# Kernel optimization log

Hardware: AMD Instinct MI355X
Metric: run time of the kernel (lower is better)

## Reference

```python
"""One layer of a hybrid streaming-encoder trunk with parallel head groups (Hymba-style).

Inputs:
  x : (BATCH, SEQ, D_MODEL) float32 residual stream
  c : (BATCH, D_MODEL) float32 per-sequence conditioning vector
  per-layer parameters stacked on a leading DEPTH axis
Output:
  (BATCH, SEQ, D_MODEL) float32

Layer l:
  (shift1, scale1, gate1, shift2, scale2, gate2) = silu(c) @ W_ada + b_ada
  h = RMSNorm(x) * (1 + scale1) + shift1
  z = h @ W_in  -> columns partitioned into [q | k | v | forget logits | conv GLU input]
  head group A (forgetting attention): per-head QK-RMSNorm, logits q.k/sqrt(d) + F[t] - F[s],
      F = cumsum(log sigmoid(w_f.x + b_f)), frame-causal mask, swept in 128-query blocks
  head group B (Conformer conv module): GLU -> causal depthwise conv (width 31)
      -> LayerNorm over channels -> swish
  each group output RMS-normalised with a learned per-channel gain (beta), concatenated,
  projected once by W_out (which also serves as the conv module's final pointwise projection)
  x = x + gate1 * out
  h = RMSNorm(x) * (1 + scale2) + shift2
  x = x + gate2 * (relu(h @ W1) ** 2 @ W2)
"""
import jax, jax.numpy as jnp
from jax import lax

D_MODEL = 1024
BATCH = 2
SEQ = 16384
DEPTH = 1

CHUNK = 64
Q_BLOCK = 2 * CHUNK
ATTN_WIDTH = D_MODEL // 2
CONV_WIDTH = D_MODEL - ATTN_WIDTH
HEAD_DIM = 64
N_HEADS = ATTN_WIDTH // HEAD_DIM
CONV_KERNEL = 31
D_FF = 4 * D_MODEL
IN_WIDTH = 3 * ATTN_WIDTH + N_HEADS + 2 * CONV_WIDTH
EPS = 1e-6


def _rmsnorm(x, g):
    xf = x.astype(jnp.float32)
    y = xf * lax.rsqrt(jnp.mean(xf * xf, axis=-1, keepdims=True) + EPS)
    return (y * g.astype(jnp.float32)).astype(x.dtype)


def _layernorm(x, g, b):
    xf = x.astype(jnp.float32)
    mu = jnp.mean(xf, axis=-1, keepdims=True)
    var = jnp.mean(jnp.square(xf - mu), axis=-1, keepdims=True)
    y = (xf - mu) * lax.rsqrt(var + EPS)
    return (y * g.astype(jnp.float32) + b.astype(jnp.float32)).astype(x.dtype)


def _fox_attention(q, k, v, log_f):
    """Forgetting attention. q,k,v: (B,S,H,Dh); log_f: (B,S,H) float32. Returns (B,S,H*Dh)."""
    B, S, H, Dh = q.shape
    nb = S // Q_BLOCK
    F = jnp.cumsum(log_f, axis=1).transpose(0, 2, 1)
    qh = q.transpose(0, 2, 1, 3)
    kh = k.transpose(0, 2, 1, 3)
    vh = v.transpose(0, 2, 1, 3)
    q_blocks = qh.reshape(B, H, nb, Q_BLOCK, Dh).transpose(2, 0, 1, 3, 4)
    F_blocks = F.reshape(B, H, nb, Q_BLOCK).transpose(2, 0, 1, 3)
    k_pos = jnp.arange(S)
    scale = HEAD_DIM ** -0.5

    def block(args):
        qb, Fb, i = args
        logits = jnp.einsum('bhqd,bhkd->bhqk', qb, kh).astype(jnp.float32) * scale
        logits = logits + Fb[..., None] - F[:, :, None, :]
        q_pos = i * Q_BLOCK + jnp.arange(Q_BLOCK)
        mask = k_pos[None, :] <= q_pos[:, None]
        logits = jnp.where(mask[None, None], logits, -jnp.inf)
        p = jax.nn.softmax(logits, axis=-1)
        return jnp.einsum('bhqk,bhkd->bhqd', p.astype(vh.dtype), vh)

    out = lax.map(block, (q_blocks, F_blocks, jnp.arange(nb)))
    return out.transpose(1, 0, 3, 2, 4).reshape(B, S, H * Dh)


def _causal_depthwise_conv(u, w, b):
    """u: (B,S,C); w: (K,C); b: (C,). Left-padded depthwise convolution over positions."""
    K, C = w.shape
    u_pad = jnp.pad(u, ((0, 0), (K - 1, 0), (0, 0)))
    y = lax.conv_general_dilated(u_pad, w[:, None, :], window_strides=(1,), padding='VALID',
                                 dimension_numbers=('NWC', 'WIO', 'NWC'),
                                 feature_group_count=C)
    return y + b


def setup_inputs(seed: int = 0) -> dict:
    key = jax.random.key(seed)
    ks = jax.random.split(key, 20)
    f32 = jnp.float32
    L, D, A, Cw, H = DEPTH, D_MODEL, ATTN_WIDTH, CONV_WIDTH, N_HEADS
    nrm = lambda k, shape, s: jax.random.normal(k, shape, f32) * s
    return {
        "x": jax.random.normal(ks[0], (BATCH, SEQ, D), f32),
        "c": jax.random.normal(ks[1], (BATCH, D), f32),
        "w_ada": nrm(ks[2], (L, D, 6 * D), 0.5 * D ** -0.5),
        "b_ada": nrm(ks[3], (L, 6 * D), 0.02),
        "norm1_g": 1.0 + nrm(ks[4], (L, D), 0.02),
        "w_in": nrm(ks[5], (L, D, IN_WIDTH), D ** -0.5),
        "q_norm_g": 1.0 + nrm(ks[6], (L, HEAD_DIM), 0.02),
        "k_norm_g": 1.0 + nrm(ks[7], (L, HEAD_DIM), 0.02),
        "b_f": jax.random.uniform(ks[8], (L, H), f32, minval=1.0, maxval=6.0),
        "conv_w": nrm(ks[9], (L, CONV_KERNEL, Cw), CONV_KERNEL ** -0.5),
        "conv_b": nrm(ks[10], (L, Cw), 0.02),
        "conv_ln_g": 1.0 + nrm(ks[11], (L, Cw), 0.02),
        "conv_ln_b": nrm(ks[12], (L, Cw), 0.02),
        "beta_attn": 1.0 + nrm(ks[13], (L, A), 0.02),
        "beta_conv": 1.0 + nrm(ks[14], (L, Cw), 0.02),
        "w_out": nrm(ks[15], (L, D, D), D ** -0.5),
        "norm2_g": 1.0 + nrm(ks[16], (L, D), 0.02),
        "w_ff1": nrm(ks[17], (L, D, D_FF), D ** -0.5),
        "w_ff2": nrm(ks[18], (L, D_FF, D), D_FF ** -0.5),
    }


def reference(x, c, w_ada, b_ada, norm1_g, w_in, q_norm_g, k_norm_g, b_f, conv_w, conv_b,
              conv_ln_g, conv_ln_b, beta_attn, beta_conv, w_out, norm2_g, w_ff1, w_ff2):
    B, S, D = x.shape
    A, H = ATTN_WIDTH, N_HEADS
    split_pts = [A, 2 * A, 3 * A, 3 * A + H]
    for l in range(DEPTH):
        mod = jax.nn.silu(c) @ w_ada[l] + b_ada[l]
        sh1, sc1, g1, sh2, sc2, g2 = [m[:, None, :] for m in jnp.split(mod, 6, axis=-1)]

        h = _rmsnorm(x, norm1_g[l]) * (1 + sc1) + sh1
        z = h @ w_in[l]
        q, k, v, fg, conv_in = jnp.split(z, split_pts, axis=-1)

        q = _rmsnorm(q.reshape(B, S, H, HEAD_DIM), q_norm_g[l])
        k = _rmsnorm(k.reshape(B, S, H, HEAD_DIM), k_norm_g[l])
        v = v.reshape(B, S, H, HEAD_DIM)
        log_f = jax.nn.log_sigmoid(fg.astype(jnp.float32) + b_f[l].astype(jnp.float32))
        attn = _fox_attention(q, k, v, log_f)

        a_lin, a_gate = jnp.split(conv_in, 2, axis=-1)
        u = a_lin * jax.nn.sigmoid(a_gate)
        u = _causal_depthwise_conv(u, conv_w[l], conv_b[l])
        u = jax.nn.silu(_layernorm(u, conv_ln_g[l], conv_ln_b[l]))

        merged = jnp.concatenate([_rmsnorm(attn, beta_attn[l]), _rmsnorm(u, beta_conv[l])], axis=-1)
        x = x + g1 * (merged @ w_out[l])

        h = _rmsnorm(x, norm2_g[l]) * (1 + sc2) + sh2
        x = x + g2 * (jnp.square(jax.nn.relu(h @ w_ff1[l])) @ w_ff2[l])
    return x
```

## Files before the change

### kernel.hip

```cpp
#include <hip/hip_runtime.h>
#include <hip/hip_cooperative_groups.h>
#include <cstdio>
#include <cstdint>
namespace pg8 {
#define PG8_LAS __attribute__((address_space(3)))
typedef unsigned short bf16_t;
typedef short bf16x8 __attribute__((ext_vector_type(8)));
typedef float f32x4 __attribute__((ext_vector_type(4)));
typedef unsigned u32x4 __attribute__((ext_vector_type(4)));
constexpr int BM = 256, BK = 64, HALF = 128, HTB = HALF * BK * 2  , STAGE_BYTES = 8 * HTB, NXCD = 8, WGM = 8;

__host__ __device__ __forceinline__ int lds_byte(int r, int c) { const int st = (r >> 4) * 2 + (c >> 5), rr = r & 15, cc = c & 31, ob = rr * 64 + cc * 2; return st * 1024 + (ob ^ (((ob >> 9) & 1) << 5)); }
__host__ __device__ __forceinline__ void stage_rc(int b, int& R, int& C) { const int st = b / 1024, sb = b % 1024, swz = sb ^ (((sb >> 9) & 1) << 5); R = (st >> 1) * 16 + swz / 64; C = (st & 1) * 32 + (swz % 64) / 2; }
__host__ __device__ __forceinline__ int perm32(int rho) { const int n = rho >> 4, i = rho & 15; return 8 * (i >> 2) + 4 * n + (i & 3); }

struct Unit { int pm, pn; };
struct Gemm { const bf16_t* A; const bf16_t* Bt; int M, N, K; };

struct StaticOrder {
    int nM, nN, nwg, G, c;
    __host__ __device__ void init(int M, int N, int G_, int c_) { nM = M / BM; nN = N / BM; nwg = nM * nN; G = G_; c = c_; }
    __host__ __device__ bool next(int i, Unit& u) const {
        const long L = (long)i * G + c; if (L >= nwg) return false;
        int wgid = (int)L; { const int q = nwg / NXCD, r = nwg % NXCD, xcd = wgid % NXCD, off = wgid / NXCD; wgid = (xcd < r ? xcd * (q + 1) : r * (q + 1) + (xcd - r) * q) + off; }
// ... 37 lines not shown
#pragma unroll
                for (int n = 0; n < 2; ++n) gv[bj][n] = (which < 2) ? *(const f32x4*)(g + 32 * bj + 8 * fq + 4 * n) * sc : (f32x4){1.f, 1.f, 1.f, 1.f};
#pragma unroll
            for (int ai = 0; ai < 2; ++ai)
#pragma unroll
                for (int m = 0; m < 4; ++m) {
                    float r = 1.f;
                    if (which < 2) { float s = 0.f;
#pragma unroll
                        for (int bj = 0; bj < 2; ++bj)
#pragma unroll
                            for (int n = 0; n < 2; ++n) { const f32x4 x = acc[ai][bj][m][n]; s += (x[0] * x[0] + x[1] * x[1]) + (x[2] * x[2] + x[3] * x[3]); }
                        s += __shfl_xor(s, 16); s += __shfl_xor(s, 32);
                        r = 1.0f / sqrtf(s * (1.0f / 64.0f) + eps); }
                    bf16_t* rowp = base + (size_t)(row0 + ai * HALF + m * 16) * 512;
#pragma unroll
                    for (int bj = 0; bj < 2; ++bj) { const f32x4 v0 = acc[ai][bj][m][0] * gv[bj][0] * r, v1 = acc[ai][bj][m][1] * gv[bj][1] * r;
                        u32x4 w; w.x = cvt_pk_bf16(v0[0], v0[1]); w.y = cvt_pk_bf16(v0[2], v0[3]); w.z = cvt_pk_bf16(v1[0], v1[1]); w.w = cvt_pk_bf16(v1[2], v1[3]);
                        *(u32x4*)(rowp + 32 * bj) = w; } }
        } else {
            bf16_t* base = U + (u.pn - 6) * 128 + 32 * wc + 8 * fq;
#pragma unroll
            for (int ai = 0; ai < 2; ++ai)
#pragma unroll
                for (int m = 0; m < 4; ++m) { float o[8];
#pragma unroll
                    for (int n = 0; n < 2; ++n)
#pragma unroll
                        for (int e = 0; e < 4; ++e) { const float lin = acc[ai][0][m][n][e], gt = acc[ai][1][m][n][e];
                            o[4 * n + e] = lin * __builtin_amdgcn_rcpf(1.0f + __builtin_amdgcn_exp2f(-1.4426950408889634f * gt)); }
                    u32x4 w; w.x = cvt_pk_bf16(o[0], o[1]); w.y = cvt_pk_bf16(o[2], o[3]); w.z = cvt_pk_bf16(o[4], o[5]); w.w = cvt_pk_bf16(o[6], o[7]);
                    *(u32x4*)(base + (size_t)(row0 + ai * HALF + m * 16) * 512) = w; }
        }
    }
};
struct EpiRes {
    static constexpr bool PERM = false, AFTER_DRAIN = false;
    const float* base; float* out; const float* gate; int gate_ld, rows_per_batch, ldc;
    __device__ __forceinline__ void operator()(const f32x4 (&acc)[2][2][4][2], const Unit& u, int wr, int wc, int fr, int fq) const {
        const int row0 = u.pm * BM + wr * 64 + fr, col0 = u.pn * BM + wc * 32 + 4 * fq;
        const float* gp = gate + (size_t)((u.pm * BM) / rows_per_batch) * gate_ld + col0;
        f32x4 gv[2][2];
#pragma unroll
        for (int bj = 0; bj < 2; ++bj)
#pragma unroll
            for (int n = 0; n < 2; ++n) gv[bj][n] = *(const f32x4*)(gp + bj * HALF + n * 16);
#pragma unroll
        for (int ai = 0; ai < 2; ++ai)
#pragma unroll
            for (int m = 0; m < 4; ++m) { const size_t off = (size_t)(row0 + ai * HALF + m * 16) * ldc + col0;
#pragma unroll
                for (int bj = 0; bj < 2; ++bj)
#pragma unroll
                    for (int n = 0; n < 2; ++n) { const f32x4 bs = *(const f32x4*)(base + off + bj * HALF + n * 16);
                        *(f32x4*)(out + off + bj * HALF + n * 16) = bs + gv[bj][n] * acc[ai][bj][m][n]; }
                if (m & 1) asm volatile("" ::: "memory"); }
    }
};

template <class Epi, class Sched, bool ALIGN_EPI = false, bool SP2 = false>
__device__ __forceinline__ void gemm_phase(PG8_LAS unsigned char* lds, const Gemm g, const Sched& S, const Epi& E) {
    int tid_ = threadIdx.x; asm volatile("" : "+v"(tid_));
    const int tid = tid_, wid = __builtin_amdgcn_readfirstlane(tid >> 6), lane = tid & 63, wr = wid >> 2, wc = wid & 3, fr = lane & 15, fq = lane >> 4;
    const int K = g.K, nt = K / BK;
    unsigned voffA[2], voffB[2];
#pragma unroll
// ... 319 lines not shown
  #undef MX3
  #undef GAPA
  #undef GAPB
  #undef EX
  #undef VRD
  #undef KRD
  #undef STEP
  #undef ENDW
  {auto rr=__builtin_amdgcn_permlane32_swap(__float_as_uint(l_reg),__float_as_uint(l_reg),false,false);l_reg=__uint_as_float(rr[0])+__uint_as_float(rr[1]);}
  if(hi==0)wsf[32+r32]=l_reg;asm volatile("s_waitcnt lgkmcnt(0)":::"memory");
  float rli[16];
  #pragma unroll
  for(int r=0;r<16;++r)rli[r]=__builtin_amdgcn_rcpf(wsf[32+crow(r,hi)]);
  bf16*Ow=O+(rowbase+q0+wid*QBLK)*DM+h*D;
  { bf16*stg=(bf16*)(shm+LDS_OST)+wid*2048;
    #pragma unroll
    for(int r=0;r<16;++r){const int orow=crow(r,hi);
      #pragma unroll
      for(int d0=0;d0<2;++d0)stg[orow*64+d0*32+r32]=__float2bfloat16(o[d0][r]*rli[r]);}
    asm volatile("s_waitcnt lgkmcnt(0)":::"memory");
    #pragma unroll
    for(int i=0;i<4;++i){const int row=i*8+(lane>>3),ch=lane&7; const u32x4 v=*(const u32x4*)(stg+row*64+ch*8); ATTN_STORE16(Ow+(long)row*DM+ch*8,v);} }
  asm volatile("s_waitcnt lgkmcnt(0)\n\ts_barrier":::"memory");
  #undef DMA_K
  #undef DMA_V
  #undef CMASK
  #undef START
  #undef RESC
  #undef ROT
  #undef CINIT
}
constexpr int ATTN_LDS_BYTES=LDS_TOTAL;
struct AttnTensors { const bf16* Q; const bf16* K; const bf16* V; bf16* O; };
constexpr float SKIP_LOG2=64.f;
__device__ __forceinline__ void f2_prepass(char*lds,const float*LOGFseq,float*F2g,int*t0row){
  typedef __attribute__((address_space(3))) float* ldsf_ptr; typedef __attribute__((address_space(3))) double* ldsd_ptr;
  int tid_=threadIdx.x; asm volatile("":"+v"(tid_)); const int tid=tid_; const f32x4_t*src=(const f32x4_t*)(LOGFseq+tid*32);
  f32x4_t v[8];
  #pragma unroll
  for(int k=0;k<8;++k)v[k]=src[k];
  double tot=0.0;
  #pragma unroll
  for(int k=0;k<8;++k){tot+=(double)v[k][0];tot+=(double)v[k][1];tot+=(double)v[k][2];tot+=(double)v[k][3];}
  const ldsd_ptr sc=(ldsd_ptr)((__attribute__((address_space(3))) char*)lds);
  sc[tid]=tot; __syncthreads();
  for(int off=1;off<512;off<<=1){ const double a=(tid>=off)?sc[tid-off]:0.0; __syncthreads(); sc[tid]+=a; __syncthreads(); }
  double run=sc[tid]-tot;
  const ldsf_ptr Fall=(ldsf_ptr)((__attribute__((address_space(3))) char*)lds+LDS_F); const ldsf_ptr Fw=Fall+tid*32;
  #pragma unroll
  for(int k=0;k<8;++k){ f32x4_t o4;
    run+=(double)v[k][0];o4[0]=(float)(run*1.4426950408889634);run+=(double)v[k][1];o4[1]=(float)(run*1.4426950408889634);
    run+=(double)v[k][2];o4[2]=(float)(run*1.4426950408889634);run+=(double)v[k][3];o4[3]=(float)(run*1.4426950408889634);
    *(__attribute__((address_space(3))) f32x4_t*)(Fw+4*k)=o4; *(f32x4_t*)(F2g+tid*32+4*k)=o4; }
  __syncthreads();
  if(tid<NQB){ const int qb=tid; const float ref=Fall[256*qb]+SKIP_LOG2; int lo=0,hi=4*qb;
    while(lo<hi){ const int mid=(lo+hi)>>1; if(Fall[64*mid+63]<=ref)hi=mid; else lo=mid+1; }
    t0row[qb]=lo&~1; }
  __syncthreads();
}
constexpr int N_EXTRA=BATCH*SEQ/32;
template<int THRL=8,class Extra> __device__ __forceinline__ void attn_phase(char*lds,const AttnTensors&T,const float*F2g,const int*t0tab,unsigned*qctr,volatile __attribute__((address_space(3))) unsigned*bc,const Extra&extra){
  typedef __attribute__((address_space(3))) float* ldsf_ptr;
  for(;;){
    int tid_=threadIdx.x; asm volatile("":"+v"(tid_)); const int tid=tid_;
    if(tid==0)bc[0]=__hip_atomic_fetch_add(qctr,1u,__ATOMIC_RELAXED,__HIP_MEMORY_SCOPE_AGENT);
    __syncthreads();
    const int idx=__builtin_amdgcn_readfirstlane((int)bc[0]);
    if(idx>=BATCH*NHEAD*NQB+N_EXTRA)break;
    if(idx>=BATCH*NHEAD*NQB){ extra(idx-BATCH*NHEAD*NQB); continue; }
    const int qb=NQB-1-idx/(BATCH*NHEAD),bh=idx%(BATCH*NHEAD);
    const int ts=__builtin_amdgcn_readfirstlane(t0tab[bh*NQB+qb]);
    const ldsf_ptr Fall=(ldsf_ptr)((__attribute__((address_space(3))) char*)lds+LDS_F); const float*Fg=F2g+(size_t)bh*SEQ;
    for(int i=64*ts+4*tid;i<256*(qb+1);i+=2048)*(__attribute__((address_space(3))) f32x4_t*)(Fall+i)=*(const f32x4_t*)(Fg+i);
    __syncthreads();
    attn_unit<THRL>(bh/NHEAD,bh%NHEAD,qb,ts,T.Q,T.K,T.V,T.O,lds);
  }
}
#undef SBAR
#undef WAIT_BAR
}
namespace cg = cooperative_groups;
constexpr int NWAVES = 8;
constexpr int BATCH = 2, T = 16384, D = 1024, H = 8, HD = 64, FF = 4096, AW = 512, CWD = 512, CK = 31;
constexpr int M = BATCH * T;
constexpr int NIN = 2560;
constexpr int W_IN_LD = 3 * AW + H + 2 * CWD;
constexpr float EPS = 1e-6f;
constexpr size_t MiB = 1u << 20;
constexpr size_t WS_CTL = 0, CTL_ZERO_BYTES = 65536;
constexpr int CW_QCTR = 64, CW_BAR = 4096;
constexpr size_t WS_F2 = 27 * MiB, WS_T0 = 28 * MiB;
constexpr size_t WS_GQK = 1 * MiB + 65536;
constexpr size_t WS_MOD = 1 * MiB;
constexpr size_t WS_WIN = 2 * MiB, WS_WO = 8 * MiB, WS_W1 = 10 * MiB, WS_W2 = 18 * MiB;
constexpr size_t WS_LOGF = 26 * MiB;
constexpr size_t WS_QO = 32 * MiB, WS_K = 64 * MiB, WS_V = 96 * MiB, WS_U = 128 * MiB;
constexpr size_t WS_MG = 160 * MiB;
constexpr size_t WS_H = 32 * MiB;
constexpr size_t WS_XN = 288 * MiB;
constexpr size_t WS_END = 352 * MiB;
constexpr int RING_OFF = 0, RING_BYTES = 131072;
constexpr int MISC_OFF = 149504;
constexpr int LDS_BYTES = 150016;
static_assert(attn_body::ATTN_LDS_BYTES <= MISC_OFF && CW_BAR * 4 + 3456 * 4 <= (int)CTL_ZERO_BYTES && pg8::STAGE_BYTES <= LDS_BYTES, "LDS map");

#define GAS __attribute__((address_space(1)))
#define LAS __attribute__((address_space(3)))
typedef unsigned short bf16;
typedef unsigned v4u __attribute__((ext_vector_type(4)));
typedef float f32x4 __attribute__((ext_vector_type(4)));
#define LDS_WAIT() asm volatile("s_waitcnt lgkmcnt(0)" ::: "memory")
__device__ __forceinline__ unsigned f2bf(float f) { unsigned u = __builtin_bit_cast(unsigned, f); return (u + 0x7fffu + ((u >> 16) & 1u)) >> 16; }
__device__ __forceinline__ unsigned pk2(float lo, float hi) { return f2bf(lo) | (f2bf(hi) << 16); }
__device__ __forceinline__ float bflo(unsigned w) { return __builtin_bit_cast(float, w << 16); }
__device__ __forceinline__ float bfhi(unsigned w) { return __builtin_bit_cast(float, w & 0xffff0000u); }

#define RLX_AGENT __ATOMIC_RELAXED, __HIP_MEMORY_SCOPE_AGENT
#define XB_TMO      128
#define XB_XCNT(j)  (256  + 64 * (j))
#define XB_XSUB(j)  (1280 + 64 * (j))
#define XB_XGEN(j)  (2304 + 64 * (j))
#define XB_TOP      3328
#define XB_TOPGEN   3392
#define XCD_BAR_WORDS 3456
#define XB_SPIN_CAP (1u << 18)

__device__ __forceinline__ unsigned xb_ld(unsigned* p)              { return __hip_atomic_load(p, __ATOMIC_RELAXED, __HIP_MEMORY_SCOPE_AGENT); }
__device__ __forceinline__ unsigned xb_add(unsigned* p, unsigned v) { return __hip_atomic_fetch_add(p, v, __ATOMIC_RELAXED, __HIP_MEMORY_SCOPE_AGENT); }
__device__ __forceinline__ unsigned xb_xcc_id() { return (unsigned)__builtin_amdgcn_s_getreg((3 << 11) | 20) & 0xFu; }
#define XB_SPIN(cond, bar) do { unsigned _sp = 0; while (cond) { __builtin_amdgcn_s_sleep(1); \
    if ((++_sp & 255u) == 0u) { if (xb_ld(&(bar)[XB_TMO])) break; if (_sp > XB_SPIN_CAP) { atomicAdd(&(bar)[XB_TMO], 1u); break; } } } } while (0)

struct XcdBarrier {
// ... 28 lines not shown
        __builtin_amdgcn_s_waitcnt(0);
        unsigned nloc = b.st[0], nx = b.st[1];
        if (nloc == 0u) { xcd_barrier_complete(bar, b.x, nloc, nx); b.st[0] = nloc; b.st[1] = nx; }
        const unsigned old = xb_add(&bar[XB_XSUB(b.x)], 1u);
        const unsigned gen = old / nloc;
        if (old + 1u == (gen + 1u) * nloc) {
            __builtin_amdgcn_fence(__ATOMIC_RELEASE, "agent");
            asm volatile("s_waitcnt vmcnt(0)" ::: "memory");
            const unsigned og = xb_add(&bar[XB_TOP], 1u);
            const unsigned tg = og / nx;
            if (og + 1u == (tg + 1u) * nx) xb_add(&bar[XB_TOPGEN], 1u);
            else XB_SPIN(xb_ld(&bar[XB_TOPGEN]) == tg, bar);
            __builtin_amdgcn_fence(__ATOMIC_ACQUIRE, "agent");
            xb_add(&bar[XB_XGEN(b.x)], 1u);
            asm volatile("s_waitcnt vmcnt(0)" ::: "memory");
        } else {
            XB_SPIN(xb_ld(&bar[XB_XGEN(b.x)]) == gen, bar);
            __builtin_amdgcn_fence(__ATOMIC_ACQUIRE, "agent");
            asm volatile("s_waitcnt vmcnt(0)" ::: "memory");
        }
    }
    __syncthreads();
}

struct Frame {
    LAS unsigned char* lds;
    int tid, lane, wave, vcu, G;
};
__device__ __forceinline__ float wave_sum(float v) {
#pragma unroll
    for (int o = 1; o < 64; o <<= 1) v += __shfl_xor(v, o);
    return v;
}
__device__ __forceinline__ void p0_transpose_blk(const float* W, int ldw, int k0, int src0, bf16* WT, int K, int dst0, LAS float* scr, int lane) {
#pragma unroll 8
    for (int i = 0; i < 32; ++i) { const int kk = 2 * i + (lane >> 5); scr[kk * 33 + (lane & 31)] = W[(size_t)(k0 + kk) * ldw + src0 + (lane & 31)]; }
    LDS_WAIT(); asm volatile("" ::: "memory");
    const int c = lane & 7;
#pragma unroll
    for (int j = 0; j < 4; ++j) { const int n = (lane >> 3) + 8 * j; const LAS float* s = scr + (8 * c) * 33 + n;
        v4u o; o.x = pk2(s[0 * 33], s[1 * 33]); o.y = pk2(s[2 * 33], s[3 * 33]); o.z = pk2(s[4 * 33], s[5 * 33]); o.w = pk2(s[6 * 33], s[7 * 33]);
        *(GAS v4u*)(WT + (size_t)(dst0 + n) * K + k0 + 8 * c) = o; }
    LDS_WAIT(); asm volatile("" ::: "memory");
}
__device__ __forceinline__ void p0a_phase(Frame& F, const float* w_in, const float* w_out, const float* w1, const float* w2, const float* c, const float* w_ada, const float* b_ada,
                                          bf16* Win_t, bf16* Wo_t, bf16* W1_t, bf16* W2_t, float* mod) {
    LAS float* scr = (LAS float*)(F.lds + RING_OFF + F.wave * 16384);
    LAS float* sl = (LAS float*)(F.lds + RING_OFF + 8 * 16384);
    for (int i = F.tid; i < BATCH * D; i += NWAVES * 64) { const float cv = c[i]; sl[i] = cv / (1.0f + __expf(-cv)); }
    __syncthreads();
    const int gw = F.vcu * NWAVES + F.wave, NGW = F.G * NWAVES;
    constexpr int I_ADA = 6 * D / 8;
    constexpr int I_IN = (D / 64) * (NIN / 32), I_O = (D / 64) * (D / 32), I_1 = (D / 64) * (FF / 32), I_2 = (FF / 64) * (D / 32);
    constexpr int NITEMS = I_IN + I_O + I_1 + I_2 + I_ADA;
    for (int it = gw; it < NITEMS; it += NGW) {
        int r = it;
        if (r < I_IN) { const int kb = r / (NIN / 32), nb = r % (NIN / 32); int src;
            if (nb < 48) { const int tile = nb >> 3, wb = nb & 7; src = tile * 256 + (wb & 3) * 64 + (wb >> 2) * 32; }
            else { const int cb = nb - 48, ct = cb >> 3, wb = cb & 7; src = 3 * AW + H + (wb >> 2) * CWD + ct * 128 + 32 * (wb & 3); }
            p0_transpose_blk(w_in, W_IN_LD, 64 * kb, src, Win_t, D, 32 * nb, scr, F.lane); continue; } r -= I_IN;
        if (r < I_O) { p0_transpose_blk(w_out, D, 64 * (r / (D / 32)), 32 * (r % (D / 32)), Wo_t, D, 32 * (r % (D / 32)), scr, F.lane); continue; } r -= I_O;
        if (r < I_1) { p0_transpose_blk(w1, FF, 64 * (r / (FF / 32)), 32 * (r % (FF / 32)), W1_t, D, 32 * (r % (FF / 32)), scr, F.lane); continue; } r -= I_1;
        if (r < I_2) { p0_transpose_blk(w2, D, 64 * (r / (D / 32)), 32 * (r % (D / 32)), W2_t, FF, 32 * (r % (D / 32)), scr, F.lane); continue; } r -= I_2;
        {
            const int ke = F.lane >> 3, n = r * 8 + (F.lane & 7); float a0 = 0.f, a1 = 0.f;
#pragma unroll 16
            for (int k = ke * 128; k < ke * 128 + 128; ++k) { const float w = w_ada[(size_t)k * (6 * D) + n]; a0 += sl[k] * w; a1 += sl[D + k] * w; }
            a0 += __shfl_xor(a0, 8); a0 += __shfl_xor(a0, 16); a0 += __shfl_xor(a0, 32); a1 += __shfl_xor(a1, 8); a1 += __shfl_xor(a1, 16); a1 += __shfl_xor(a1, 32);
            if (F.lane < 8) { const float bb = b_ada[n]; mod[n] = a0 + bb; mod[6 * D + n] = a1 + bb; }
        }
    }
}
template <bool FG>
__device__ __forceinline__ void norm_rows_phase(Frame& F, const float* xin, const float* g, const float* sh, const float* sc  , bf16* XN,
                                                const float* w_in, const float* b_f, float* logf) {
    const int gw = F.vcu * NWAVES + F.wave, NGW = F.G * NWAVES;
    LAS float* wf = (LAS float*)(F.lds + RING_OFF);
    if (FG) {
        for (int k = F.tid; k < D; k += NWAVES * 64) { const f32x4* s = (const f32x4*)(w_in + (size_t)k * W_IN_LD + 3 * AW); const f32x4 a = s[0], b = s[1];
            wf[0 * D + k] = a[0]; wf[1 * D + k] = a[1]; wf[2 * D + k] = a[2]; wf[3 * D + k] = a[3]; wf[4 * D + k] = b[0]; wf[5 * D + k] = b[1]; wf[6 * D + k] = b[2]; wf[7 * D + k] = b[3]; }
        __syncthreads();
    }
#pragma unroll 1
    for (int b = 0; b < BATCH; ++b) {
        f32x4 av[4], sv[4];
#pragma unroll
        for (int j = 0; j < 4; ++j) { const int c0 = 4 * F.lane + 256 * j; const f32x4 gg = *(const f32x4*)(g + c0), s1 = *(const f32x4*)(sc + (size_t)b * 6 * D + c0);
            av[j] = gg * (s1 + 1.0f); sv[j] = *(const f32x4*)(sh + (size_t)b * 6 * D + c0); }
        f32x4 nv[4];
        if (gw < T) { const GAS f32x4* xr = (const GAS f32x4*)(xin + (size_t)(b * T + gw) * D) + F.lane;
#pragma unroll
            for (int j = 0; j < 4; ++j) nv[j] = xr[64 * j]; }
#pragma unroll 1
        for (int t = gw; t < T; t += NGW) {
            const int m = b * T + t;
            f32x4 v[4]; float s = 0.f;
#pragma unroll
            for (int j = 0; j < 4; ++j) v[j] = nv[j];
            if (t + NGW < T) { const GAS f32x4* xr = (const GAS f32x4*)(xin + (size_t)(m + NGW) * D) + F.lane;
#pragma unroll
                for (int j = 0; j < 4; ++j) nv[j] = xr[64 * j]; }
#pragma unroll
            for (int j = 0; j < 4; ++j) s += (v[j].x * v[j].x + v[j].y * v[j].y) + (v[j].z * v[j].z + v[j].w * v[j].w);
            const float r = 1.0f / sqrtf(wave_sum(s) * (1.f / D) + EPS);
#pragma unroll
            for (int j = 0; j < 4; ++j) v[j] = v[j] * r * av[j] + sv[j];
            GAS unsigned long long* o8 = (GAS unsigned long long*)(XN + (size_t)m * D) + F.lane;
#pragma unroll
            for (int j = 0; j < 4; ++j) o8[64 * j] = (unsigned long long)pk2(v[j].x, v[j].y) | ((unsigned long long)pk2(v[j].z, v[j].w) << 32);
            if (FG) {
                float z = 0.f;
#pragma unroll
                for (int h = 0; h < 8; ++h) { float p = 0.f;
#pragma unroll
                    for (int j = 0; j < 4; ++j) { const f32x4 w4 = *(const LAS f32x4*)(wf + h * D + 4 * F.lane + 256 * j); p += (v[j][0] * w4[0] + v[j][1] * w4[1]) + (v[j][2] * w4[2] + v[j][3] * w4[3]); }
                    const float q = wave_sum(p); z = (F.lane == h) ? q : z; }
                if (F.lane < 8) { z += b_f[F.lane]; const float ls = fminf(z, 0.f) - log1pf(expf(-fabsf(z))); logf[(size_t)(b * 8 + F.lane) * T + t] = ls; }
            }
        }
    }
}
struct ConvArgs { const bf16* U; const float *conv_w, *conv_b, *ln_g, *ln_b, *beta_c; bf16* MG; };
__device__ __forceinline__ void conv_tile(LAS unsigned char* ldsb, const ConvArgs& A, int tile) {
    int t_ = threadIdx.x; asm volatile("" : "+v"(t_)); const int c = t_, lane = c & 63, wave = __builtin_amdgcn_readfirstlane(c >> 6);
    LAS float* ybuf = (LAS float*)(ldsb + RING_OFF);
    float w[CK];
#pragma unroll
    for (int j = 0; j < CK; ++j) w[j] = A.conv_w[j * CWD + c];
    const float cb = A.conv_b[c];
    const int r0 = tile * 32, tb = r0 % T;
    float win[62];
#pragma unroll
    for (int i = 0; i < 62; ++i) { const bool ok = (tb - 30 + i) >= 0; const unsigned short raw = ok ? A.U[(size_t)(r0 - 30 + i) * CWD + c] : (unsigned short)0; win[i] = __builtin_bit_cast(float, (unsigned)raw << 16); }
#pragma unroll
    for (int o = 0; o < 32; ++o) { float a = cb;
#pragma unroll
        for (int j = 0; j < CK; ++j) a = fmaf(w[j], win[o + j], a);
        ybuf[o * CWD + c] = a; }
    __syncthreads();
    const int c8 = lane * 8;
    const f32x4 lg0 = *(const f32x4*)(A.ln_g + c8), lg1 = *(const f32x4*)(A.ln_g + c8 + 4), lb0 = *(const f32x4*)(A.ln_b + c8), lb1 = *(const f32x4*)(A.ln_b + c8 + 4), bc0 = *(const f32x4*)(A.beta_c + c8), bc1 = *(const f32x4*)(A.beta_c + c8 + 4);
#pragma unroll
    for (int rr = 0; rr < 4; ++rr) {
        const int row = wave * 4 + rr; const size_t m = (size_t)r0 + row;
        f32x4 y0 = *(const LAS f32x4*)(ybuf + row * CWD + c8), y1 = *(const LAS f32x4*)(ybuf + row * CWD + c8 + 4);
        const float mu = wave_sum((y0[0] + y0[1]) + (y0[2] + y0[3]) + (y1[0] + y1[1]) + (y1[2] + y1[3])) * (1.f / CWD);
        y0 = y0 - mu; y1 = y1 - mu;
        const float var = wave_sum((y0[0] * y0[0] + y0[1] * y0[1]) + (y0[2] * y0[2] + y0[3] * y0[3]) + (y1[0] * y1[0] + y1[1] * y1[1]) + (y1[2] * y1[2] + y1[3] * y1[3])) * (1.f / CWD);
        const float rstd = 1.0f / sqrtf(var + EPS);
        y0 = y0 * rstd * lg0 + lb0; y1 = y1 * rstd * lg1 + lb1;
        float ss = 0.f;
#pragma unroll
// ... 12 lines not shown
    for (int m = gw; m < M; m += NGW) {
        const v4u aw = *(const GAS v4u*)(AO + (size_t)m * AW + c8);
        f32x4 a0 = {bflo(aw.x), bfhi(aw.x), bflo(aw.y), bfhi(aw.y)}, a1 = {bflo(aw.z), bfhi(aw.z), bflo(aw.w), bfhi(aw.w)};
        const float sa = wave_sum((a0[0] * a0[0] + a0[1] * a0[1]) + (a0[2] * a0[2] + a0[3] * a0[3]) + (a1[0] * a1[0] + a1[1] * a1[1]) + (a1[2] * a1[2] + a1[3] * a1[3]));
        const float ra = 1.0f / sqrtf(sa * (1.f / AW) + EPS);
        a0 = a0 * ra * b0; a1 = a1 * ra * b1;
        v4u oa; oa.x = pk2(a0[0], a0[1]); oa.y = pk2(a0[2], a0[3]); oa.z = pk2(a1[0], a1[1]); oa.w = pk2(a1[2], a1[3]);
        *(GAS v4u*)(MG + (size_t)m * D + c8) = oa;
    }
}

struct Args { const float* in[19]; float* out; unsigned char* ws; };
#ifndef PH_MASK
#define PH_MASK 0xFFFF
#endif
__global__ void __launch_bounds__(NWAVES * 64, 2) fwd_megakernel(Args args) {
    extern __shared__ __attribute__((aligned(16))) unsigned char lds[];
    cg::grid_group grid = cg::this_grid();
    Frame F;
#define MKFRAME() do { int t_ = threadIdx.x; asm volatile("" : "+v"(t_)); F.lds = (LAS unsigned char*)lds; F.tid = t_; F.lane = F.tid & 63; F.wave = __builtin_amdgcn_readfirstlane(F.tid >> 6); \
        F.G = gridDim.x; const int bx = blockIdx.x; F.vcu = (F.G % 8 == 0) ? (bx % 8) * (F.G / 8) + bx / 8 : bx; } while (0)
    MKFRAME();
    unsigned char* ws = args.ws;
    for (int u = F.tid; u < 128; u += NWAVES * 64) ((LAS unsigned*)(F.lds + MISC_OFF))[u] = 0u;
    __syncthreads();
    unsigned* ctl = (unsigned*)(ws + WS_CTL);
    volatile LAS unsigned* MISC = (volatile LAS unsigned*)((LAS unsigned char*)lds + MISC_OFF);
    const XcdBarrier bar = xcd_barrier_post(ctl + CW_BAR, MISC + 8);
#define GRID_BAR() xcd_barrier(bar)
    const float *x = args.in[0], *cvec = args.in[1], *w_ada = args.in[2], *b_ada = args.in[3], *norm1_g = args.in[4], *w_in = args.in[5], *q_norm_g = args.in[6], *k_norm_g = args.in[7],
                *b_f = args.in[8], *conv_w = args.in[9], *conv_b = args.in[10], *conv_ln_g = args.in[11], *conv_ln_b = args.in[12], *beta_attn = args.in[13], *beta_conv = args.in[14],
                *w_out = args.in[15], *norm2_g = args.in[16], *w_ff1 = args.in[17], *w_ff2 = args.in[18];
    float* out = args.out;
    float* mod = (float*)(ws + WS_MOD); float* logf = (float*)(ws + WS_LOGF); float* gqk = (float*)(ws + WS_GQK);
    bf16 *Win_t = (bf16*)(ws + WS_WIN), *Wo_t = (bf16*)(ws + WS_WO), *W1_t = (bf16*)(ws + WS_W1), *W2_t = (bf16*)(ws + WS_W2);
    bf16 *QO = (bf16*)(ws + WS_QO), *KB = (bf16*)(ws + WS_K), *VB = (bf16*)(ws + WS_V), *UB = (bf16*)(ws + WS_U), *MG = (bf16*)(ws + WS_MG), *HB = (bf16*)(ws + WS_H), *XN = (bf16*)(ws + WS_XN);

    p0a_phase(F, w_in, w_out, w_ff1, w_ff2, cvec, w_ada, b_ada, Win_t, Wo_t, W1_t, W2_t, mod);
    if (blockIdx.x == 0 && F.tid < 128) gqk[F.tid] = F.tid < 64 ? q_norm_g[F.tid] : k_norm_g[F.tid - 64];
    GRID_BAR();
    if (args.ws == nullptr) grid.sync();
    MKFRAME();
    norm_rows_phase<true>(F, x, norm1_g, mod, mod + D, XN, w_in, b_f, logf);
    GRID_BAR();
    if (blockIdx.x < BATCH * H) attn_body::f2_prepass((char*)lds + RING_OFF, logf + (size_t)blockIdx.x * T, (float*)(ws + WS_F2) + (size_t)blockIdx.x * T, (int*)(ws + WS_T0) + blockIdx.x * 64);
    {
        pg8::Gemm g{XN, Win_t, M, NIN, D}; pg8::StaticOrder S; S.init(M, NIN, F.G, (int)blockIdx.x);
        pg8::EpiIn E{QO, (size_t)(WS_K - WS_QO) / 2, UB, gqk, attn_body::C2, EPS};
        pg8::gemm_phase<pg8::EpiIn, pg8::StaticOrder, PG8_ALIGN, PG8_SP2>(F.lds + RING_OFF, g, S, E);
    }
    GRID_BAR();
    {
        const attn_body::AttnTensors AT{(const attn_body::bf16*)QO, (const attn_body::bf16*)KB, (const attn_body::bf16*)VB, (attn_body::bf16*)QO};
        const ConvArgs CA{UB, conv_w, conv_b, conv_ln_g, conv_ln_b, beta_conv, MG};
        attn_body::attn_phase<8>((char*)lds + RING_OFF, AT, (const float*)(ws + WS_F2), (const int*)(ws + WS_T0), ctl + CW_QCTR, MISC, [&](int tile) { conv_tile((LAS unsigned char*)lds, CA, tile); });
    }
    GRID_BAR();
    MKFRAME();
    p2b_phase(F, QO, beta_attn, MG);
    GRID_BAR();
    {
        pg8::Gemm g{MG, Wo_t, M, D, D}; pg8::StaticOrder S; S.init(M, D, F.G, (int)blockIdx.x);
        pg8::EpiRes E{x, out, mod + 2 * D, 6 * D, T, D};
        pg8::gemm_phase<pg8::EpiRes, pg8::StaticOrder, PG8_ALIGN, PG8_SP2>(F.lds + RING_OFF, g, S, E);
    }
    GRID_BAR();
    MKFRAME();
    norm_rows_phase<false>(F, out, norm2_g, mod + 3 * D, mod + 4 * D, XN, nullptr, nullptr, nullptr);
    GRID_BAR();
    {
        pg8::Gemm g{XN, W1_t, M, FF, D}; pg8::StaticOrder S; S.init(M, FF, F.G, (int)blockIdx.x);
        pg8::EpiRelu2 E{HB, FF};
        pg8::gemm_phase<pg8::EpiRelu2, pg8::StaticOrder, PG8_ALIGN, PG8_SP2>(F.lds + RING_OFF, g, S, E);
    }
    GRID_BAR();
    {
        pg8::Gemm g{HB, W2_t, M, D, FF}; pg8::StaticOrder S; S.init(M, D, F.G, (int)blockIdx.x);
        pg8::EpiRes E{out, out, mod + 5 * D, 6 * D, T, D};
        pg8::gemm_phase<pg8::EpiRes, pg8::StaticOrder, PG8_ALIGN, PG8_SP2>(F.lds + RING_OFF, g, S, E);
    }
}

extern "C" void kernel_launch(void* const* d_in, const int* in_sizes, int n_in, void* d_out, int out_size, void* d_ws, size_t ws_size, hipStream_t stream) {
    static int grid = 0;
    if (grid == 0) {
        if (n_in != 19 || in_sizes[0] != M * D || out_size != M * D || ws_size < WS_END) { fprintf(stderr, "kernel_launch: unexpected shapes (n_in %d, in0 %d, out %d, ws %zu); nothing launched\n", n_in, n_in > 0 ? in_sizes[0] : -1, out_size, ws_size); grid = -1; return; }
        int dev = 0, cus = 0, per_cu = 0;
        if (hipGetDevice(&dev) != hipSuccess || hipDeviceGetAttribute(&cus, hipDeviceAttributeMultiprocessorCount, dev) != hipSuccess) { grid = -1; return; }
        if (hipFuncSetAttribute((const void*)fwd_megakernel, hipFuncAttributeMaxDynamicSharedMemorySize, LDS_BYTES) != hipSuccess) { fprintf(stderr, "kernel_launch: hipFuncSetAttribute failed\n"); grid = -1; return; }
        if (hipOccupancyMaxActiveBlocksPerMultiprocessor(&per_cu, (const void*)fwd_megakernel, NWAVES * 64, LDS_BYTES) != hipSuccess || per_cu < 1) { fprintf(stderr, "kernel_launch: occupancy query reports %d blocks per CU\n", per_cu); (void)hipGetLastError(); grid = -1; return; }
        grid = cus * per_cu;
    }
    if (grid < 0) return;
    if (hipMemsetAsync((char*)d_ws + WS_CTL, 0, CTL_ZERO_BYTES, stream) != hipSuccess) { fprintf(stderr, "kernel_launch: hipMemsetAsync failed\n"); return; }
    Args a{};
    for (int i = 0; i < 19; ++i) a.in[i] = (const float*)d_in[i];
    a.out = (float*)d_out; a.ws = (unsigned char*)d_ws;
    void* params[] = {&a};
    const hipError_t le = hipLaunchCooperativeKernel((const void*)fwd_megakernel, dim3(grid), dim3(NWAVES * 64), params, LDS_BYTES, stream);
    if (le != hipSuccess) fprintf(stderr, "kernel_launch: cooperative launch failed: %s (grid %d)\n", hipGetErrorString(le), grid);
}
```

Measured before the change: 1.151 ms.

## Fuse second RMSNorm into out-proj and FF1 epilogues, restructure weight prep

Removes the separate norm2 row pass. The out-projection epilogue now writes the residual, a gain/scale-premultiplied bf16 activation, and per-tile partial sums of squares. The FF1 epilogue finishes the RMS normalisation and adds the shift folded through W1 (c2, precomputed from shift2 @ W1). The weight transpose is also rewritten to use vector loads with two items in flight, the adaLN matvec is reorganised per block, the norm1 row prefetch goes two rows ahead, the attention template parameter changes from 8 to 32, and the skip threshold drops from 64 to 48. Together these save one grid barrier and a full read/write of the residual stream. In exchange the shift is applied through bf16 W1 and the lower skip threshold may change accuracy.

After: 1.079 ms. 6.3% less time.

```diff
diff --git a/kernel.hip b/kernel.hip
--- a/kernel.hip
+++ b/kernel.hip
@@ -93,6 +93,58 @@
                     u32x4 w; w.x = cvt_pk_bf16(o[0], o[1]); w.y = cvt_pk_bf16(o[2], o[3]); w.z = cvt_pk_bf16(o[4], o[5]); w.w = cvt_pk_bf16(o[6], o[7]);
                     *(u32x4*)(base + (size_t)(row0 + ai * HALF + m * 16) * 512) = w; }
         }
+    }
+};
+struct EpiResNorm {
+    static constexpr bool PERM = false, AFTER_DRAIN = false;
+    const float* base; float* out; const float* gate; const float* ng; const float* sc; bf16_t* A2; float* ssq; int gate_ld, rows_per_batch, ldc;
+    __device__ __forceinline__ void operator()(const f32x4 (&acc)[2][2][4][2], const Unit& u, int wr, int wc, int fr, int fq) const {
+        typedef unsigned u32x2v __attribute__((ext_vector_type(2)));
+        const int row0 = u.pm * BM + wr * 64 + fr, col0 = u.pn * BM + wc * 32 + 4 * fq;
+        const size_t bo = (size_t)((u.pm * BM) / rows_per_batch) * gate_ld + col0;
+        f32x4 gv[2][2], av[2][2];
+#pragma unroll
+        for (int bj = 0; bj < 2; ++bj)
+#pragma unroll
+            for (int n = 0; n < 2; ++n) { gv[bj][n] = *(const f32x4*)(gate + bo + bj * HALF + n * 16); av[bj][n] = *(const f32x4*)(ng + col0 + bj * HALF + n * 16) * (*(const f32x4*)(sc + bo + bj * HALF + n * 16) + 1.0f); }
+#pragma unroll
+        for (int ai = 0; ai < 2; ++ai)
+#pragma unroll
+            for (int m = 0; m < 4; ++m) { const int row = row0 + ai * HALF + m * 16; const size_t off = (size_t)row * ldc + col0; float s = 0.f;
+#pragma unroll
+                for (int bj = 0; bj < 2; ++bj)
+#pragma unroll
+                    for (int n = 0; n < 2; ++n) { const f32x4 bs = *(const f32x4*)(base + off + bj * HALF + n * 16); const f32x4 o = bs + gv[bj][n] * acc[ai][bj][m][n];
+                        *(f32x4*)(out + off + bj * HALF + n * 16) = o; s += (o[0] * o[0] + o[1] * o[1]) + (o[2] * o[2] + o[3] * o[3]);
+                        const f32x4 a = o * av[bj][n]; u32x2v w; w.x = cvt_pk_bf16(a[0], a[1]); w.y = cvt_pk_bf16(a[2], a[3]); *(u32x2v*)(A2 + off + bj * HALF + n * 16) = w; }
+                s += __shfl_xor(s, 16); s += __shfl_xor(s, 32);
+                if (fq == 0) ssq[(size_t)row * 16 + u.pn * 4 + wc] = s;
+                if (m & 1) asm volatile("" ::: "memory"); }
+    }
+};
+struct EpiUp {
+    static constexpr bool PERM = true, AFTER_DRAIN = false;
+    bf16_t* O; int ldc; const float* ssq; const float* c2; int rows_per_batch; float inv_d, eps;
+    __device__ __forceinline__ void operator()(const f32x4 (&acc)[2][2][4][2], const Unit& u, int wr, int wc, int fr, int fq) const {
+        const int row0 = u.pm * BM + wr * 64 + fr; const int col0 = u.pn * BM + wc * 32 + 8 * fq;
+        const float* cp = c2 + (size_t)((u.pm * BM) / rows_per_batch) * ldc + col0;
+        f32x4 cv[2][2];
+#pragma unroll
+        for (int bj = 0; bj < 2; ++bj)
+#pragma unroll
+            for (int n = 0; n < 2; ++n) cv[bj][n] = *(const f32x4*)(cp + bj * HALF + 4 * n);
+#pragma unroll
+        for (int ai = 0; ai < 2; ++ai)
+#pragma unroll
+            for (int m = 0; m < 4; ++m) { const int row = row0 + ai * HALF + m * 16; bf16_t* rowp = O + (size_t)row * ldc + col0;
+                const f32x4* sp = (const f32x4*)(ssq + (size_t)row * 16); const f32x4 s0 = sp[0], s1 = sp[1], s2 = sp[2], s3 = sp[3];
+                const float tot = (((s0[0] + s0[1]) + (s0[2] + s0[3])) + ((s1[0] + s1[1]) + (s1[2] + s1[3]))) + (((s2[0] + s2[1]) + (s2[2] + s2[3])) + ((s3[0] + s3[1]) + (s3[2] + s3[3])));
+                const float r = 1.0f / sqrtf(tot * inv_d + eps);
+#pragma unroll
+                for (int bj = 0; bj < 2; ++bj) { f32x4 v0 = acc[ai][bj][m][0] * r + cv[bj][0], v1 = acc[ai][bj][m][1] * r + cv[bj][1];
+                    v0 = __builtin_elementwise_max(v0, (f32x4){0.f, 0.f, 0.f, 0.f}); v1 = __builtin_elementwise_max(v1, (f32x4){0.f, 0.f, 0.f, 0.f}); v0 = v0 * v0; v1 = v1 * v1;
+                    u32x4 w; w.x = cvt_pk_bf16(v0[0], v0[1]); w.y = cvt_pk_bf16(v0[2], v0[3]); w.z = cvt_pk_bf16(v1[0], v1[1]); w.w = cvt_pk_bf16(v1[2], v1[3]);
+                    *(u32x4*)(rowp + bj * HALF) = w; } }
     }
 };
 struct EpiRes {
@@ -478,7 +530,7 @@
 }
 constexpr int ATTN_LDS_BYTES=LDS_TOTAL;
 struct AttnTensors { const bf16* Q; const bf16* K; const bf16* V; bf16* O; };
-constexpr float SKIP_LOG2=64.f;
+constexpr float SKIP_LOG2=48.f;
 __device__ __forceinline__ void f2_prepass(char*lds,const float*LOGFseq,float*F2g,int*t0row){
   typedef __attribute__((address_space(3))) float* ldsf_ptr; typedef __attribute__((address_space(3))) double* ldsd_ptr;
   int tid_=threadIdx.x; asm volatile("":"+v"(tid_)); const int tid=tid_; const f32x4_t*src=(const f32x4_t*)(LOGFseq+tid*32);
@@ -544,7 +596,9 @@
 constexpr size_t WS_MG = 160 * MiB;
 constexpr size_t WS_H = 32 * MiB;
 constexpr size_t WS_XN = 288 * MiB;
-constexpr size_t WS_END = 352 * MiB;
+constexpr size_t WS_C2 = 1 * MiB + 131072;
+constexpr size_t WS_SSQ = 352 * MiB;
+constexpr size_t WS_END = 354 * MiB;
 constexpr int RING_OFF = 0, RING_BYTES = 131072;
 constexpr int MISC_OFF = 149504;
 constexpr int LDS_BYTES = 150016;
@@ -639,48 +693,67 @@
     for (int o = 1; o < 64; o <<= 1) v += __shfl_xor(v, o);
     return v;
 }
-__device__ __forceinline__ void p0_transpose_blk(const float* W, int ldw, int k0, int src0, bf16* WT, int K, int dst0, LAS float* scr, int lane) {
-#pragma unroll 8
-    for (int i = 0; i < 32; ++i) { const int kk = 2 * i + (lane >> 5); scr[kk * 33 + (lane & 31)] = W[(size_t)(k0 + kk) * ldw + src0 + (lane & 31)]; }
+struct TItem { const float* src; bf16* dst; int ldw, K; };
+__device__ __forceinline__ void ti_load(const TItem& t, int lane, f32x4 (&v)[8]) {
+#pragma unroll
+    for (int i = 0; i < 8; ++i) v[i] = *(const GAS f32x4*)(t.src + (size_t)((lane >> 3) + 8 * i) * t.ldw + 4 * (lane & 7));
+}
+__device__ __forceinline__ void ti_store(const TItem& t, int lane, const f32x4 (&v)[8], LAS float* scr) {
+#pragma unroll
+    for (int i = 0; i < 8; ++i) { LAS float* p = scr + ((lane >> 3) + 8 * i) * 33 + 4 * (lane & 7); p[0] = v[i][0]; p[1] = v[i][1]; p[2] = v[i][2]; p[3] = v[i][3]; }
     LDS_WAIT(); asm volatile("" ::: "memory");
     const int c = lane & 7;
 #pragma unroll
     for (int j = 0; j < 4; ++j) { const int n = (lane >> 3) + 8 * j; const LAS float* s = scr + (8 * c) * 33 + n;
         v4u o; o.x = pk2(s[0 * 33], s[1 * 33]); o.y = pk2(s[2 * 33], s[3 * 33]); o.z = pk2(s[4 * 33], s[5 * 33]); o.w = pk2(s[6 * 33], s[7 * 33]);
-        *(GAS v4u*)(WT + (size_t)(dst0 + n) * K + k0 + 8 * c) = o; }
+        *(GAS v4u*)(t.dst + (size_t)n * t.K + 8 * c) = o; }
     LDS_WAIT(); asm volatile("" ::: "memory");
 }
 __device__ __forceinline__ void p0a_phase(Frame& F, const float* w_in, const float* w_out, const float* w1, const float* w2, const float* c, const float* w_ada, const float* b_ada,
                                           bf16* Win_t, bf16* Wo_t, bf16* W1_t, bf16* W2_t, float* mod) {
-    LAS float* scr = (LAS float*)(F.lds + RING_OFF + F.wave * 16384);
-    LAS float* sl = (LAS float*)(F.lds + RING_OFF + 8 * 16384);
-    for (int i = F.tid; i < BATCH * D; i += NWAVES * 64) { const float cv = c[i]; sl[i] = cv / (1.0f + __expf(-cv)); }
-    __syncthreads();
+    LAS float* scr = (LAS float*)(F.lds + RING_OFF + F.wave * 16896);
+    LAS float* sl = (LAS float*)(F.lds + RING_OFF + 8 * 16896);
+    LAS float* red = sl + BATCH * D;
     const int gw = F.vcu * NWAVES + F.wave, NGW = F.G * NWAVES;
-    constexpr int I_ADA = 6 * D / 8;
+    if (F.vcu < 6 * D / 64) {
+        for (int i = F.tid; i < BATCH * D; i += NWAVES * 64) { const float cv = c[i]; sl[i] = cv / (1.0f + __expf(-cv)); }
+        __syncthreads();
+        const int ks = F.lane >> 4, c4 = F.lane & 15, kb = 128 * F.wave + 32 * ks; const float* wp = w_ada + (size_t)kb * (6 * D) + 64 * F.vcu + 4 * c4;
+        f32x4 a0 = {0.f, 0.f, 0.f, 0.f}, a1 = {0.f, 0.f, 0.f, 0.f};
+#pragma unroll 16
+        for (int i = 0; i < 32; ++i) { const f32x4 w = *(const GAS f32x4*)(wp + (size_t)i * (6 * D)); a0 += w * sl[kb + i]; a1 += w * sl[D + kb + i]; }
+#pragma unroll
+        for (int e = 0; e < 4; ++e) { a0[e] += __shfl_xor(a0[e], 16); a0[e] += __shfl_xor(a0[e], 32); a1[e] += __shfl_xor(a1[e], 16); a1[e] += __shfl_xor(a1[e], 32); }
+        if (F.lane < 16) { *(LAS f32x4*)(red + (F.wave * 2 + 0) * 64 + 4 * c4) = a0; *(LAS f32x4*)(red + (F.wave * 2 + 1) * 64 + 4 * c4) = a1; }
+        __syncthreads();
+        if (F.tid < 128) { const int bb = F.tid >> 6, n = F.tid & 63; float a = 0.f;
+#pragma unroll
+            for (int w = 0; w < 8; ++w) a += red[(w * 2 + bb) * 64 + n];
+            mod[(size_t)bb * 6 * D + 64 * F.vcu + n] = a + b_ada[64 * F.vcu + n]; }
+    }
     constexpr int I_IN = (D / 64) * (NIN / 32), I_O = (D / 64) * (D / 32), I_1 = (D / 64) * (FF / 32), I_2 = (FF / 64) * (D / 32);
-    constexpr int NITEMS = I_IN + I_O + I_1 + I_2 + I_ADA;
-    for (int it = gw; it < NITEMS; it += NGW) {
-        int r = it;
+    constexpr int NITEMS = I_IN + I_O + I_1 + I_2;
+    auto decode = [&](int r) -> TItem {
         if (r < I_IN) { const int kb = r / (NIN / 32), nb = r % (NIN / 32); int src;
             if (nb < 48) { const int tile = nb >> 3, wb = nb & 7; src = tile * 256 + (wb & 3) * 64 + (wb >> 2) * 32; }
             else { const int cb = nb - 48, ct = cb >> 3, wb = cb & 7; src = 3 * AW + H + (wb >> 2) * CWD + ct * 128 + 32 * (wb & 3); }
-            p0_transpose_blk(w_in, W_IN_LD, 64 * kb, src, Win_t, D, 32 * nb, scr, F.lane); continue; } r -= I_IN;
-        if (r < I_O) { p0_transpose_blk(w_out, D, 64 * (r / (D / 32)), 32 * (r % (D / 32)), Wo_t, D, 32 * (r % (D / 32)), scr, F.lane); continue; } r -= I_O;
-        if (r < I_1) { p0_transpose_blk(w1, FF, 64 * (r / (FF / 32)), 32 * (r % (FF / 32)), W1_t, D, 32 * (r % (FF / 32)), scr, F.lane); continue; } r -= I_1;
-        if (r < I_2) { p0_transpose_blk(w2, D, 64 * (r / (D / 32)), 32 * (r % (D / 32)), W2_t, FF, 32 * (r % (D / 32)), scr, F.lane); continue; } r -= I_2;
-        {
-            const int ke = F.lane >> 3, n = r * 8 + (F.lane & 7); float a0 = 0.f, a1 = 0.f;
-#pragma unroll 16
-            for (int k = ke * 128; k < ke * 128 + 128; ++k) { const float w = w_ada[(size_t)k * (6 * D) + n]; a0 += sl[k] * w; a1 += sl[D + k] * w; }
-            a0 += __shfl_xor(a0, 8); a0 += __shfl_xor(a0, 16); a0 += __shfl_xor(a0, 32); a1 += __shfl_xor(a1, 8); a1 += __shfl_xor(a1, 16); a1 += __shfl_xor(a1, 32);
-            if (F.lane < 8) { const float bb = b_ada[n]; mod[n] = a0 + bb; mod[6 * D + n] = a1 + bb; }
-        }
+            return TItem{w_in + (size_t)(64 * kb) * W_IN_LD + src, Win_t + (size_t)(32 * nb) * D + 64 * kb, W_IN_LD, D}; } r -= I_IN;
+        if (r < I_O) { const int kb = r / (D / 32), nb = r % (D / 32); return TItem{w_out + (size_t)(64 * kb) * D + 32 * nb, Wo_t + (size_t)(32 * nb) * D + 64 * kb, D, D}; } r -= I_O;
+        if (r < I_1) { const int kb = r / (FF / 32), nb = r % (FF / 32); return TItem{w1 + (size_t)(64 * kb) * FF + 32 * nb, W1_t + (size_t)(32 * nb) * D + 64 * kb, FF, D}; } r -= I_1;
+        { const int kb = r / (D / 32), nb = r % (D / 32); return TItem{w2 + (size_t)(64 * kb) * D + 32 * nb, W2_t + (size_t)(32 * nb) * FF + 64 * kb, D, FF}; }
+    };
+#pragma unroll 1
+    for (int it = gw; it < NITEMS; it += 2 * NGW) {
+        const bool two = it + NGW < NITEMS;
+        const TItem ta = decode(it), tb = decode(two ? it + NGW : it);
+        f32x4 va[8], vb[8];
+        ti_load(ta, F.lane, va); if (two) ti_load(tb, F.lane, vb);
+        ti_store(ta, F.lane, va, scr); if (two) ti_store(tb, F.lane, vb, scr + 64 * 33);
     }
 }
 template <bool FG>
 __device__ __forceinline__ void norm_rows_phase(Frame& F, const float* xin, const float* g, const float* sh, const float* sc  , bf16* XN,
-                                                const float* w_in, const float* b_f, float* logf) {
+                                                const float* w_in, const float* b_f, float* logf, const bf16* W1_t, const float* sh2, float* c2) {
     const int gw = F.vcu * NWAVES + F.wave, NGW = F.G * NWAVES;
     LAS float* wf = (LAS float*)(F.lds + RING_OFF);
     if (FG) {
@@ -694,19 +767,8 @@
 #pragma unroll
         for (int j = 0; j < 4; ++j) { const int c0 = 4 * F.lane + 256 * j; const f32x4 gg = *(const f32x4*)(g + c0), s1 = *(const f32x4*)(sc + (size_t)b * 6 * D + c0);
             av[j] = gg * (s1 + 1.0f); sv[j] = *(const f32x4*)(sh + (size_t)b * 6 * D + c0); }
-        f32x4 nv[4];
-        if (gw < T) { const GAS f32x4* xr = (const GAS f32x4*)(xin + (size_t)(b * T + gw) * D) + F.lane;
-#pragma unroll
-            for (int j = 0; j < 4; ++j) nv[j] = xr[64 * j]; }
-#pragma unroll 1
-        for (int t = gw; t < T; t += NGW) {
-            const int m = b * T + t;
-            f32x4 v[4]; float s = 0.f;
-#pragma unroll
-            for (int j = 0; j < 4; ++j) v[j] = nv[j];
-            if (t + NGW < T) { const GAS f32x4* xr = (const GAS f32x4*)(xin + (size_t)(m + NGW) * D) + F.lane;
-#pragma unroll
-                for (int j = 0; j < 4; ++j) nv[j] = xr[64 * j]; }
+        auto do_row = [&](f32x4 (&v)[4], int t) {
+            const int m = b * T + t; float s = 0.f;
 #pragma unroll
             for (int j = 0; j < 4; ++j) s += (v[j].x * v[j].x + v[j].y * v[j].y) + (v[j].z * v[j].z + v[j].w * v[j].w);
             const float r = 1.0f / sqrtf(wave_sum(s) * (1.f / D) + EPS);
@@ -724,7 +786,35 @@
                     const float q = wave_sum(p); z = (F.lane == h) ? q : z; }
                 if (F.lane < 8) { z += b_f[F.lane]; const float ls = fminf(z, 0.f) - log1pf(expf(-fabsf(z))); logf[(size_t)(b * 8 + F.lane) * T + t] = ls; }
             }
+        };
+        f32x4 n1[4], n2[4];
+        { const GAS f32x4* xa = (const GAS f32x4*)(xin + (size_t)(b * T + gw) * D) + F.lane;
+#pragma unroll
+            for (int j = 0; j < 4; ++j) n1[j] = xa[64 * j];
+            if (gw + NGW < T) {
+#pragma unroll
+                for (int j = 0; j < 4; ++j) n2[j] = xa[(size_t)NGW * (D / 4) + 64 * j]; } }
+#pragma unroll 1
+        for (int t = gw; t < T; t += NGW) {
+            f32x4 v[4];
+#pragma unroll
+            for (int j = 0; j < 4; ++j) { v[j] = n1[j]; n1[j] = n2[j]; }
+            if (t + 2 * NGW < T) { const GAS f32x4* xa = (const GAS f32x4*)(xin + (size_t)(b * T + t + 2 * NGW) * D) + F.lane;
+#pragma unroll
+                for (int j = 0; j < 4; ++j) n2[j] = xa[64 * j]; }
+            do_row(v, t);
         }
+    }
+    if (FG) {
+        float s0[16], s1[16];
+#pragma unroll
+        for (int e = 0; e < 16; ++e) { s0[e] = sh2[F.lane * 16 + e]; s1[e] = sh2[6 * D + F.lane * 16 + e]; }
+        for (int n = gw; n < FF; n += NGW) { const GAS v4u* wp = (const GAS v4u*)(W1_t + (size_t)n * D + F.lane * 16); const v4u w0 = wp[0], w1 = wp[1];
+            const float wv[16] = {bflo(w0.x), bfhi(w0.x), bflo(w0.y), bfhi(w0.y), bflo(w0.z), bfhi(w0.z), bflo(w0.w), bfhi(w0.w), bflo(w1.x), bfhi(w1.x), bflo(w1.y), bfhi(w1.y), bflo(w1.z), bfhi(w1.z), bflo(w1.w), bfhi(w1.w)};
+            float a0 = 0.f, a1 = 0.f;
+#pragma unroll
+            for (int e = 0; e < 16; ++e) { a0 += s0[e] * wv[e]; a1 += s1[e] * wv[e]; }
+            a0 = wave_sum(a0); a1 = wave_sum(a1); if (F.lane == 0) { c2[n] = a0; c2[FF + n] = a1; } }
     }
 }
 struct ConvArgs { const bf16* U; const float *conv_w, *conv_b, *ln_g, *ln_b, *beta_c; bf16* MG; };
@@ -803,7 +893,7 @@
                 *b_f = args.in[8], *conv_w = args.in[9], *conv_b = args.in[10], *conv_ln_g = args.in[11], *conv_ln_b = args.in[12], *beta_attn = args.in[13], *beta_conv = args.in[14],
                 *w_out = args.in[15], *norm2_g = args.in[16], *w_ff1 = args.in[17], *w_ff2 = args.in[18];
     float* out = args.out;
-    float* mod = (float*)(ws + WS_MOD); float* logf = (float*)(ws + WS_LOGF); float* gqk = (float*)(ws + WS_GQK);
+    float* mod = (float*)(ws + WS_MOD); float* logf = (float*)(ws + WS_LOGF); float* gqk = (float*)(ws + WS_GQK); float* c2 = (float*)(ws + WS_C2); float* ssq2 = (float*)(ws + WS_SSQ);
     bf16 *Win_t = (bf16*)(ws + WS_WIN), *Wo_t = (bf16*)(ws + WS_WO), *W1_t = (bf16*)(ws + WS_W1), *W2_t = (bf16*)(ws + WS_W2);
     bf16 *QO = (bf16*)(ws + WS_QO), *KB = (bf16*)(ws + WS_K), *VB = (bf16*)(ws + WS_V), *UB = (bf16*)(ws + WS_U), *MG = (bf16*)(ws + WS_MG), *HB = (bf16*)(ws + WS_H), *XN = (bf16*)(ws + WS_XN);
 
@@ -812,7 +902,7 @@
     GRID_BAR();
     if (args.ws == nullptr) grid.sync();
     MKFRAME();
-    norm_rows_phase<true>(F, x, norm1_g, mod, mod + D, XN, w_in, b_f, logf);
+    norm_rows_phase<true>(F, x, norm1_g, mod, mod + D, XN, w_in, b_f, logf, W1_t, mod + 3 * D, c2);
     GRID_BAR();
     if (blockIdx.x < BATCH * H) attn_body::f2_prepass((char*)lds + RING_OFF, logf + (size_t)blockIdx.x * T, (float*)(ws + WS_F2) + (size_t)blockIdx.x * T, (int*)(ws + WS_T0) + blockIdx.x * 64);
     {
@@ -824,7 +914,7 @@
     {
         const attn_body::AttnTensors AT{(const attn_body::bf16*)QO, (const attn_body::bf16*)KB, (const attn_body::bf16*)VB, (attn_body::bf16*)QO};
         const ConvArgs CA{UB, conv_w, conv_b, conv_ln_g, conv_ln_b, beta_conv, MG};
-        attn_body::attn_phase<8>((char*)lds + RING_OFF, AT, (const float*)(ws + WS_F2), (const int*)(ws + WS_T0), ctl + CW_QCTR, MISC, [&](int tile) { conv_tile((LAS unsigned char*)lds, CA, tile); });
+        attn_body::attn_phase<32>((char*)lds + RING_OFF, AT, (const float*)(ws + WS_F2), (const int*)(ws + WS_T0), ctl + CW_QCTR, MISC, [&](int tile) { conv_tile((LAS unsigned char*)lds, CA, tile); });
     }
     GRID_BAR();
     MKFRAME();
@@ -832,17 +922,14 @@
     GRID_BAR();
     {
         pg8::Gemm g{MG, Wo_t, M, D, D}; pg8::StaticOrder S; S.init(M, D, F.G, (int)blockIdx.x);
-        pg8::EpiRes E{x, out, mod + 2 * D, 6 * D, T, D};
-        pg8::gemm_phase<pg8::EpiRes, pg8::StaticOrder, PG8_ALIGN, PG8_SP2>(F.lds + RING_OFF, g, S, E);
-    }
-    GRID_BAR();
-    MKFRAME();
-    norm_rows_phase<false>(F, out, norm2_g, mod + 3 * D, mod + 4 * D, XN, nullptr, nullptr, nullptr);
+        pg8::EpiResNorm E{x, out, mod + 2 * D, norm2_g, mod + 4 * D, XN, ssq2, 6 * D, T, D};
+        pg8::gemm_phase<pg8::EpiResNorm, pg8::StaticOrder, PG8_ALIGN, PG8_SP2>(F.lds + RING_OFF, g, S, E);
+    }
     GRID_BAR();
     {
         pg8::Gemm g{XN, W1_t, M, FF, D}; pg8::StaticOrder S; S.init(M, FF, F.G, (int)blockIdx.x);
-        pg8::EpiRelu2 E{HB, FF};
-        pg8::gemm_phase<pg8::EpiRelu2, pg8::StaticOrder, PG8_ALIGN, PG8_SP2>(F.lds + RING_OFF, g, S, E);
+        pg8::EpiUp E{HB, FF, ssq2, c2, T, 1.0f / D, EPS};
+        pg8::gemm_phase<pg8::EpiUp, pg8::StaticOrder, PG8_ALIGN, PG8_SP2>(F.lds + RING_OFF, g, S, E);
     }
     GRID_BAR();
     {
```
